# Kernel optimization log

Measured on AMD Instinct MI355X. Metric: run time of the kernel, lower is better.

The kernel has to match this reference:

```python
"""One inference step of a 2-layer hybrid streaming encoder (chunk-causal, CHUNK = 64 frames).

Per layer (pre-RMSNorm before each sub-layer, plain residual adds):
  x += 1/2 * SwiGLU_1(rms(x))                                   (macaron half-step)
  h  = rms(x); z = h @ W_in + b_in   (one combined projection, columns split into
       q | k | v | B | C | h_conv | gate_attn | gate_conv)
  a  = sliding-window (128, whole chunks) GQA with per-head attention sinks, NoPE
  c  = B * dwconv3_causal(C * h_conv)                           (short gated conv)
  x += W_o( sigmoid(gate_attn) * (a @ W_oa) + sigmoid(gate_conv) * (c @ W_oc) )
  x += 1/2 * SwiGLU_2(rms(x))                                   (macaron half-step)
Final RMSNorm.

Chunk-causal attention: a query in chunk c reads every key in chunks c-2, c-1, c.

Inputs:
  x_prompt   (BATCH, SEQ, D_MODEL)        first SEQ frames of new streams (positions 0..SEQ-1)
  x_sample   (DEC_BATCH, DEC_SEQ, D_MODEL) next frames (positions PAST_LEN..PAST_LEN+DEC_SEQ-1)
  cache_k, cache_v (DEPTH, DEC_BATCH, WIN_KEEP, N_KV_HEADS, HEAD_DIM), WIN_KEEP = min(WINDOW, PAST_LEN):
             K/V rows of positions PAST_LEN-WIN_KEEP..PAST_LEN-1
  state_conv (DEPTH, DEC_BATCH, CONV_WIDTH-1, D_CONV): last conv-input rows (C * h_conv)
  followed by the weights (stacked over DEPTH).
Returns the tuple
  (y_prompt      (BATCH, SEQ, D_MODEL),
   y_sample      (DEC_BATCH, DEC_SEQ, D_MODEL),
   new_k_prompt  (DEPTH, BATCH, WIN_KEEP, N_KV_HEADS, HEAD_DIM),
   new_v_prompt  (DEPTH, BATCH, WIN_KEEP, N_KV_HEADS, HEAD_DIM),
   new_conv_prompt (DEPTH, BATCH, CONV_WIDTH-1, D_CONV),
   new_k_sample  (DEPTH, DEC_BATCH, WIN_KEEP, N_KV_HEADS, HEAD_DIM),
   new_v_sample  (DEPTH, DEC_BATCH, WIN_KEEP, N_KV_HEADS, HEAD_DIM),
   new_conv_sample (DEPTH, DEC_BATCH, CONV_WIDTH-1, D_CONV))
"""
import jax, jax.numpy as jnp
from jax import lax

D_MODEL = 1024
BATCH = 8
SEQ = 8192
DEPTH = 2
DEC_BATCH = 16
DEC_SEQ = 32
PAST_LEN = 1024

CHUNK = 64
N_HEADS = 16
N_KV_HEADS = 2
HEAD_DIM = 64
GROUP = N_HEADS // N_KV_HEADS
Q_DIM = N_HEADS * HEAD_DIM
KV_DIM = N_KV_HEADS * HEAD_DIM
WINDOW = 128
WIN_CHUNKS = WINDOW // CHUNK
SPAN = (WIN_CHUNKS + 1) * CHUNK
D_CONV = D_MODEL
CONV_WIDTH = 3
D_FF = 2816
EPS = 1e-6
ATTN_SCALE = HEAD_DIM ** -0.5
SPLITS = (Q_DIM, KV_DIM, KV_DIM, D_CONV, D_CONV, D_CONV, D_MODEL, D_MODEL)
N_IN = sum(SPLITS)
SPLIT_AT = tuple(sum(SPLITS[:i + 1]) for i in range(len(SPLITS) - 1))


def rms_norm(x, g):
    xf = x.astype(jnp.float32)
    y = xf * lax.rsqrt(jnp.mean(xf * xf, axis=-1, keepdims=True) + EPS)
    return (y * g.astype(jnp.float32)).astype(x.dtype)


def half_ffn(x, g, w_gate, w_up, w_down):
    h = rms_norm(x, g)
    return x + 0.5 * ((jax.nn.silu(h @ w_gate) * (h @ w_up)) @ w_down)


def mixer_inputs(x, g, w_in, b_in):
    h = rms_norm(x, g)
    return jnp.split(h @ w_in + b_in, SPLIT_AT, axis=-1)


def sink_softmax(s, sink):
    m = jnp.maximum(jnp.max(s, axis=-1, keepdims=True), sink)
    e = jnp.exp(s - m)
    return e / (jnp.sum(e, axis=-1, keepdims=True) + jnp.exp(sink - m))


def banded_sink_attention(q, k, v, sinks):
    b, n = q.shape[:2]
    nc = n // CHUNK
    qc = q.reshape(b, nc, CHUNK, N_KV_HEADS, GROUP, HEAD_DIM)

    def windows(t):
        tp = jnp.pad(t.reshape(b, n, N_KV_HEADS, HEAD_DIM),
                     ((0, 0), (WIN_CHUNKS * CHUNK, 0), (0, 0), (0, 0)))
        tp = tp.reshape(b, nc + WIN_CHUNKS, CHUNK, N_KV_HEADS, HEAD_DIM)
        return jnp.concatenate([tp[:, i:i + nc] for i in range(WIN_CHUNKS + 1)], axis=2)

    kw, vw = windows(k), windows(v)
    s = jnp.einsum('bcqhgd,bcjhd->bchgqj', qc, kw,
                   preferred_element_type=jnp.float32) * ATTN_SCALE
    key_chunk = jnp.arange(nc)[:, None] - WIN_CHUNKS + jnp.arange(SPAN)[None, :] // CHUNK
    s = jnp.where((key_chunk >= 0)[None, :, None, None, None, :], s, -jnp.inf)
    sink = sinks.astype(jnp.float32).reshape(1, 1, N_KV_HEADS, GROUP, 1, 1)
    p = sink_softmax(s, sink).astype(vw.dtype)
    o = jnp.einsum('bchgqj,bcjhd->bcqhgd', p, vw)
    return o.reshape(b, n, Q_DIM)


def sample_sink_attention(q, k_all, v_all, sinks):
    b, n = q.shape[:2]
    qs = q.reshape(b, n, N_KV_HEADS, GROUP, HEAD_DIM)
    s = jnp.einsum('bqhgd,bjhd->bhgqj', qs, k_all,
                   preferred_element_type=jnp.float32) * ATTN_SCALE
    sink = sinks.astype(jnp.float32).reshape(1, N_KV_HEADS, GROUP, 1, 1)
    p = sink_softmax(s, sink).astype(v_all.dtype)
    o = jnp.einsum('bhgqj,bjhd->bqhgd', p, v_all)
    return o.reshape(b, n, Q_DIM)


def causal_dwconv(up, w, n):
    out = up[:, 0:n] * w[0]
    for j in range(1, CONV_WIDTH):
        out = out + up[:, j:j + n] * w[j]
    return out


def merge_branches(attn, conv, g_attn, g_conv, w_o_attn, w_o_conv, w_o):
    m = jax.nn.sigmoid(g_attn) * (attn @ w_o_attn) + jax.nn.sigmoid(g_conv) * (conv @ w_o_conv)
    return m @ w_o


def setup_inputs(seed: int = 0) -> dict:
    key = jax.random.key(seed)
    ks = jax.random.split(key, 24)

    def nrm(k, shape, scale):
        return jax.random.normal(k, shape, jnp.float32) * scale

    win_keep = min(WINDOW, PAST_LEN)
    return {
        "x_prompt": nrm(ks[0], (BATCH, SEQ, D_MODEL), 1.0),
        "x_sample": nrm(ks[1], (DEC_BATCH, DEC_SEQ, D_MODEL), 1.0),
        "cache_k": nrm(ks[2], (DEPTH, DEC_BATCH, win_keep, N_KV_HEADS, HEAD_DIM), 1.0),
        "cache_v": nrm(ks[3], (DEPTH, DEC_BATCH, win_keep, N_KV_HEADS, HEAD_DIM), 1.0),
        "state_conv": nrm(ks[4], (DEPTH, DEC_BATCH, CONV_WIDTH - 1, D_CONV), 1.0),
        "norm_ffn1": 1.0 + nrm(ks[5], (DEPTH, D_MODEL), 0.05),
        "w1_gate": nrm(ks[6], (DEPTH, D_MODEL, D_FF), D_MODEL ** -0.5),
        "w1_up": nrm(ks[7], (DEPTH, D_MODEL, D_FF), D_MODEL ** -0.5),
        "w1_down": nrm(ks[8], (DEPTH, D_FF, D_MODEL), D_FF ** -0.5),
        "norm_mix": 1.0 + nrm(ks[9], (DEPTH, D_MODEL), 0.05),
        "w_in": nrm(ks[10], (DEPTH, D_MODEL, N_IN), D_MODEL ** -0.5),
        "b_in": nrm(ks[11], (DEPTH, N_IN), 0.02),
        "sinks": nrm(ks[12], (DEPTH, N_HEADS), 0.5),
        "conv_w": nrm(ks[13], (DEPTH, CONV_WIDTH, D_CONV), CONV_WIDTH ** -0.5),
        "w_o_attn": nrm(ks[14], (DEPTH, Q_DIM, D_MODEL), Q_DIM ** -0.5),
        "w_o_conv": nrm(ks[15], (DEPTH, D_CONV, D_MODEL), D_CONV ** -0.5),
        "w_o": nrm(ks[16], (DEPTH, D_MODEL, D_MODEL), D_MODEL ** -0.5),
        "norm_ffn2": 1.0 + nrm(ks[17], (DEPTH, D_MODEL), 0.05),
        "w2_gate": nrm(ks[18], (DEPTH, D_MODEL, D_FF), D_MODEL ** -0.5),
        "w2_up": nrm(ks[19], (DEPTH, D_MODEL, D_FF), D_MODEL ** -0.5),
        "w2_down": nrm(ks[20], (DEPTH, D_FF, D_MODEL), D_FF ** -0.5),
        "norm_final": 1.0 + nrm(ks[21], (D_MODEL,), 0.05),
    }


def reference(x_prompt, x_sample, cache_k, cache_v, state_conv,
              norm_ffn1, w1_gate, w1_up, w1_down,
              norm_mix, w_in, b_in, sinks, conv_w, w_o_attn, w_o_conv, w_o,
              norm_ffn2, w2_gate, w2_up, w2_down, norm_final):
    xp, xs = x_prompt, x_sample
    n_p, n_s = xp.shape[1], xs.shape[1]
    keep_s = cache_k.shape[2]
    keep_p = min(WINDOW, n_p)
    kp_l, vp_l, cp_l, ks_l, vs_l, cs_l = [], [], [], [], [], []
    for l in range(DEPTH):
        xp = half_ffn(xp, norm_ffn1[l], w1_gate[l], w1_up[l], w1_down[l])
        xs = half_ffn(xs, norm_ffn1[l], w1_gate[l], w1_up[l], w1_down[l])

        q, k, v, b_gate, c_gate, h_conv, g_attn, g_conv = mixer_inputs(xp, norm_mix[l], w_in[l], b_in[l])
        attn = banded_sink_attention(q, k, v, sinks[l])
        u = c_gate * h_conv
        up = jnp.pad(u, ((0, 0), (CONV_WIDTH - 1, 0), (0, 0)))
        conv = b_gate * causal_dwconv(up, conv_w[l], n_p)
        xp = xp + merge_branches(attn, conv, g_attn, g_conv, w_o_attn[l], w_o_conv[l], w_o[l])
        bp = xp.shape[0]
        kp_l.append(k[:, n_p - keep_p:].reshape(bp, keep_p, N_KV_HEADS, HEAD_DIM))
        vp_l.append(v[:, n_p - keep_p:].reshape(bp, keep_p, N_KV_HEADS, HEAD_DIM))
        cp_l.append(u[:, n_p - (CONV_WIDTH - 1):])

        q, k, v, b_gate, c_gate, h_conv, g_attn, g_conv = mixer_inputs(xs, norm_mix[l], w_in[l], b_in[l])
        bs = xs.shape[0]
        k_all = jnp.concatenate([cache_k[l], k.reshape(bs, n_s, N_KV_HEADS, HEAD_DIM)], axis=1)
        v_all = jnp.concatenate([cache_v[l], v.reshape(bs, n_s, N_KV_HEADS, HEAD_DIM)], axis=1)
        attn = sample_sink_attention(q, k_all, v_all, sinks[l])
        u = c_gate * h_conv
        up = jnp.concatenate([state_conv[l], u], axis=1)
        conv = b_gate * causal_dwconv(up, conv_w[l], n_s)
        xs = xs + merge_branches(attn, conv, g_attn, g_conv, w_o_attn[l], w_o_conv[l], w_o[l])
        ks_l.append(k_all[:, -keep_s:])
        vs_l.append(v_all[:, -keep_s:])
        cs_l.append(up[:, -(CONV_WIDTH - 1):])

        xp = half_ffn(xp, norm_ffn2[l], w2_gate[l], w2_up[l], w2_down[l])
        xs = half_ffn(xs, norm_ffn2[l], w2_gate[l], w2_up[l], w2_down[l])

    y_prompt = rms_norm(xp, norm_final)
    y_sample = rms_norm(xs, norm_final)
    return (y_prompt, y_sample, jnp.stack(kp_l), jnp.stack(vp_l), jnp.stack(cp_l),
            jnp.stack(ks_l), jnp.stack(vs_l), jnp.stack(cs_l))
```

## Files before the change

### kernel.hip

```cpp
#include <hip/hip_runtime.h>
#include <hip/hip_cooperative_groups.h>
#include <cstdio>
#include <cstdint>
namespace cg = cooperative_groups;

constexpr int DM = 1024, DFF = 2816, NIN = 6400;
constexpr int NB = 8, SEQ = 8192, SBAT = 16, SSEQ = 32;
constexpr int MP = NB * SEQ, MS = SBAT * SSEQ, MT = MP + MS;
constexpr float EPS = 1e-6f, LOG2E = 1.4426950408889634f;
constexpr float QSCALE = 0.125f * LOG2E;

typedef float f32x2_t __attribute__((ext_vector_type(2)));
typedef __bf16 bf16x2_t __attribute__((ext_vector_type(2)));
__device__ __forceinline__ unsigned cvtpk(float lo, float hi) { f32x2_t v = {lo, hi}; bf16x2_t b = __builtin_convertvector(v, bf16x2_t); return __builtin_bit_cast(unsigned, b); }
__device__ __forceinline__ float bflo(unsigned w) { return __uint_as_float(w << 16); }
__device__ __forceinline__ float bfhi(unsigned w) { return __uint_as_float(w & 0xffff0000u); }
__device__ __forceinline__ float fast_sigmoid(float z) { return __builtin_amdgcn_rcpf(1.0f + __builtin_amdgcn_exp2f(-z * LOG2E)); }

namespace pg8 {
#define PG8_LAS __attribute__((address_space(3)))
typedef unsigned short bf16_t;
typedef short bf16x8 __attribute__((ext_vector_type(8)));
typedef float f32x4 __attribute__((ext_vector_type(4)));
typedef unsigned u32x4 __attribute__((ext_vector_type(4)));
// ... 228 lines not shown
            PG8_LDB(B1, 1, 1); PG8_STAGE(PG8_SB(1, 0), b3, voffB);
            PG8_BAR; PG8_WAIT_L(0); PG8_MMA(0, 1, At, B1); PG8_BAR;
            PG8_LDA(At, 1, 1); PG8_STAGE(PG8_SA(1, 0), a3, voffA);
            PG8_BAR; PG8_WAIT_L(0); PG8_MMA(1, 0, At, B0); PG8_BAR; PG8_SCHED;
            PG8_STAGE(PG8_SB(1, 1), b3 + hstep, voffB);
            PG8_WAIT_V(6); PG8_BAR; PG8_MMA(1, 1, At, B1); PG8_BAR;
            }
        }
        if constexpr (ALIGN_EPI) { if (wr == 0) PG8_BAR; }
        if constexpr (!Epi::AFTER_DRAIN) { E(acc, cur, wr, wc, fr, fq); S.done(cur); }
        if (!has_next) break;
#pragma unroll
        for (int a = 0; a < 2; ++a)
#pragma unroll
            for (int b = 0; b < 2; ++b)
#pragma unroll
                for (int m = 0; m < 4; ++m)
#pragma unroll
                    for (int n = 0; n < 2; ++n) acc[a][b][m][n] = (f32x4){0.f, 0.f, 0.f, 0.f};
        cur = nxt; cA = nA; cB = nB; ++ui;
        if constexpr (ALIGN_EPI) { if (wr == 1) PG8_BAR; }
    }
    PG8_WAIT_V(0);
    if constexpr (!ALIGN_EPI) { if (wr == 0) PG8_BAR; }
    PG8_BAR;
    if constexpr (Epi::AFTER_DRAIN) { E.fused(acc, cur, wr, wc, fr, fq, lds, wid, lane); S.done(cur); }
#undef PG8_SA
#undef PG8_SB
#undef PG8_STAGE
#undef PG8_LDA
#undef PG8_LDB
#undef PG8_MMA
#undef PG8_WAIT_V
#undef PG8_WAIT_L
#undef PG8_BAR
#undef PG8_SCHED
}
}

#define GAS __attribute__((address_space(1)))
#define LAS __attribute__((address_space(3)))
typedef unsigned short bf16;
typedef float f32x4 __attribute__((ext_vector_type(4)));
typedef float f32x16 __attribute__((ext_vector_type(16)));
typedef unsigned u32x4 __attribute__((ext_vector_type(4)));
typedef short bf16x8 __attribute__((ext_vector_type(8)));
typedef short s16x4 __attribute__((ext_vector_type(4)));
constexpr size_t MiB = 1u << 20;
constexpr size_t WS_SS = 960 * MiB;
constexpr size_t WS_BAR = 2 * MiB;
constexpr size_t WS_BIAS = 3 * MiB;
constexpr size_t WS_W = 4 * MiB;
constexpr size_t E_W1GU = 0, E_W1D = E_W1GU + (size_t)2 * DFF * DM, E_WIN = E_W1D + (size_t)DM * DFF, E_WOA = E_WIN + (size_t)NIN * DM, E_WOC = E_WOA + (size_t)DM * DM,
                 E_WO = E_WOC + (size_t)DM * DM, E_W2GU = E_WO + (size_t)DM * DM, E_W2D = E_W2GU + (size_t)2 * DFF * DM, E_LAYER = E_W2D + (size_t)DM * DFF;
constexpr size_t WS_XB = 116 * MiB;
constexpr size_t ACT = (size_t)MT * DM * 2;
constexpr size_t WS_Q = 246 * MiB, WS_BG = WS_Q + ACT, WS_U = WS_BG + ACT, WS_SA = WS_U + ACT, WS_SC = WS_SA + ACT, WS_KV = WS_SC + ACT, WS_END = WS_KV + (size_t)MT * 256 * 2;
constexpr size_t WS_H = WS_Q;
static_assert(WS_W + 2 * E_LAYER * 2 <= WS_XB && WS_XB + ACT <= WS_Q && WS_H + (size_t)MT * DFF * 2 <= WS_SA && WS_END <= WS_SS && WS_SS + (size_t)7 * MT * 64 <= (size_t)1024 * MiB, "d_ws map");
constexpr size_t O_YP = 0, O_YS = (size_t)MP * DM, O_KP = O_YS + (size_t)MS * DM, O_VP = O_KP + 2 * 8 * 128 * 128, O_CP = O_VP + 2 * 8 * 128 * 128, O_KS = O_CP + 2 * 8 * 2 * 1024,
                 O_VS = O_KS + 2 * 16 * 128 * 128, O_CS = O_VS + 2 * 16 * 128 * 128, O_END = O_CS + 2 * 16 * 2 * 1024;

#ifndef MK_SKIP
#define MK_SKIP 0
#endif
#ifndef MK_DUP
#define MK_DUP 0
#endif
constexpr int NWAVES = 8, NTHR = 512;
constexpr int LDS_BYTES = 135168;

struct Args {
    const float* x_prompt; const float* x_sample; const float* cache_k; const float* cache_v; const float* state_conv;
    const float* norm_ffn1; const float* w1_gate; const float* w1_up; const float* w1_down;
    const float* norm_mix; const float* w_in; const float* b_in; const float* sinks; const float* conv_w; const float* w_o_attn; const float* w_o_conv; const float* w_o;
    const float* norm_ffn2; const float* w2_gate; const float* w2_up; const float* w2_down; const float* norm_final;
    float* out; unsigned char* ws;
};

__device__ __forceinline__ float wave_sum(float v) {
#pragma unroll
    for (int o = 1; o < 64; o <<= 1) v += __shfl_xor(v, o);
    return v;
}
#define LDS_WAIT() asm volatile("s_waitcnt lgkmcnt(0)" ::: "memory")

__device__ __forceinline__ void transpose_item(const float* W, int K, int N, const float* gain, bf16* WT, int dst_row0, LAS float* scr, int k0, int n0, int lane) {
#pragma unroll 8
    for (int i = 0; i < 32; ++i) { const int kk = 2 * i + (lane >> 5); float v = W[(size_t)(k0 + kk) * N + n0 + (lane & 31)]; if (gain) v *= gain[k0 + kk]; scr[kk * 33 + (lane & 31)] = v; }
    LDS_WAIT(); asm volatile("" ::: "memory");
    const int c = lane & 7;
#pragma unroll
    for (int j = 0; j < 4; ++j) { const int n = (lane >> 3) + 8 * j; const LAS float* s = scr + (8 * c) * 33 + n;
        u32x4 o; o.x = cvtpk(s[0 * 33], s[1 * 33]); o.y = cvtpk(s[2 * 33], s[3 * 33]); o.z = cvtpk(s[4 * 33], s[5 * 33]); o.w = cvtpk(s[6 * 33], s[7 * 33]);
        *(u32x4*)(WT + (size_t)(dst_row0 + n) * K + k0 + 8 * c) = o; }
    LDS_WAIT(); asm volatile("" ::: "memory");
}
__device__ __forceinline__ int win_map(int n) {
    if (n < 2304 || n >= 4352) return n;
    if (n < 3328) { const int f = n - 2304; return 2304 + 256 * (f >> 7) + (f & 127); }
    const int f = n - 3328; return 2304 + 256 * (f >> 7) + 128 + (f & 127);
}
__device__ __forceinline__ int gu_map(int f, int up) { return 256 * (f >> 7) + 128 * up + (f & 127); }

__device__ __forceinline__ void prologue(const Args& a, LAS unsigned char* lds, int tid, int lane, int wave) {
    LAS float* scr = (LAS float*)(lds + wave * 16384);
    const int gw = blockIdx.x * NWAVES + wave, NGW = gridDim.x * NWAVES;
    bf16* Wb = (bf16*)(a.ws + WS_W);
    constexpr int I_G = 16 * 88, I_D = 44 * 32, I_IN = 16 * 200, I_O = 16 * 32, I_LAYER = 6 * I_G + I_IN + 3 * I_O;
    static_assert(I_G == I_D, "item counts");
    for (int it = gw; it < 2 * I_LAYER; it += NGW) {
        const int l = it / I_LAYER; int r = it - l * I_LAYER; bf16* Wl = Wb + (size_t)l * E_LAYER;
        if (r < 2 * I_G) { const int up = r >= I_G; if (up) r -= I_G; const int kb = r / 88, nb = r % 88;
            transpose_item((up ? a.w1_up : a.w1_gate) + (size_t)l * DM * DFF, DM, DFF, a.norm_ffn1 + l * DM, Wl + E_W1GU, gu_map(nb * 32, up), scr, kb * 64, nb * 32, lane); continue; } r -= 2 * I_G;
        if (r < I_D) { const int kb = r / 32, nb = r % 32; transpose_item(a.w1_down + (size_t)l * DFF * DM, DFF, DM, nullptr, Wl + E_W1D, nb * 32, scr, kb * 64, nb * 32, lane); continue; } r -= I_D;
        if (r < I_IN) { const int kb = r / 200, nb = r % 200; transpose_item(a.w_in + (size_t)l * DM * NIN, DM, NIN, a.norm_mix + l * DM, Wl + E_WIN, win_map(nb * 32), scr, kb * 64, nb * 32, lane); continue; } r -= I_IN;
        if (r < 3 * I_O) { const int w = r / I_O; r -= w * I_O; const int kb = r / 32, nb = r % 32; const float* src = (w == 0 ? a.w_o_attn : w == 1 ? a.w_o_conv : a.w_o) + (size_t)l * DM * DM;
            transpose_item(src, DM, DM, nullptr, Wl + (w == 0 ? E_WOA : w == 1 ? E_WOC : E_WO), nb * 32, scr, kb * 64, nb * 32, lane); continue; } r -= 3 * I_O;
        if (r < 2 * I_G) { const int up = r >= I_G; if (up) r -= I_G; const int kb = r / 88, nb = r % 88;
            transpose_item((up ? a.w2_up : a.w2_gate) + (size_t)l * DM * DFF, DM, DFF, a.norm_ffn2 + l * DM, Wl + E_W2GU, gu_map(nb * 32, up), scr, kb * 64, nb * 32, lane); continue; } r -= 2 * I_G;
        { const int kb = r / 32, nb = r % 32; transpose_item(a.w2_down + (size_t)l * DFF * DM, DFF, DM, nullptr, Wl + E_W2D, nb * 32, scr, kb * 64, nb * 32, lane); }
    }
    float* ss = (float*)(a.ws + WS_SS); bf16* XB = (bf16*)(a.ws + WS_XB);
    for (int m = gw; m < MT; m += NGW) {
        const float* xr = (m < MP) ? a.x_prompt + (size_t)m * DM : a.x_sample + (size_t)(m - MP) * DM;
        f32x4 v[4]; float s = 0.f;
#pragma unroll
        for (int j = 0; j < 4; ++j) { v[j] = ((const f32x4*)xr)[lane + 64 * j]; s += (v[j].x * v[j].x + v[j].y * v[j].y) + (v[j].z * v[j].z + v[j].w * v[j].w); }
        s = wave_sum(s); if (lane < 16) ss[(size_t)m * 16 + lane] = (lane == 0) ? s : 0.f;
        unsigned long long* o8 = (unsigned long long*)(XB + (size_t)m * DM) + lane;
#pragma unroll
        for (int j = 0; j < 4; ++j) o8[64 * j] = (unsigned long long)cvtpk(v[j].x, v[j].y) | ((unsigned long long)cvtpk(v[j].z, v[j].w) << 32);
    }
    const int gt = blockIdx.x * NTHR + tid, NGT = gridDim.x * NTHR;
    { unsigned* bw = (unsigned*)(a.ws + WS_BAR); for (int i = gt; i < 3456  ; i += NGT) bw[i] = 0u; }
    float* bp = (float*)(a.ws + WS_BIAS);
    for (int i = gt; i < 2 * NIN; i += NGT) { const int l = i / NIN, n = i - l * NIN; bp[l * NIN + win_map(n)] = a.b_in[i]; }
}

constexpr int KS_STRIDE = 144, VT_STRIDE = 408;
constexpr int LDS_KS = 0, LDS_VT = 192 * KS_STRIDE, LDS_WSF = LDS_VT + 64 * VT_STRIDE, ATT_LDS = LDS_WSF + NWAVES * 32 * 4;
constexpr int N_ATT_ITEMS = 32 + NB * 128 * 2;
__device__ __forceinline__ int crow(int r, int hi) { return (r & 3) + 8 * (r >> 2) + 4 * hi; }

__device__ __forceinline__ void attn_item(LAS unsigned char* lds, const bf16* QI, bf16* AO, const bf16* KV, const float* ck, const float* cv, const float* sinks, int item, int tid, int lane, int wave) {
    int qrow0, nqb, blo, bhi, h, sb = 0; long kvrow0 = 0; bool sample;
    if (item < 32) { sample = true; sb = item >> 1; h = item & 1; qrow0 = MP + sb * 32; nqb = 1; blo = 0; bhi = 5; }
    else { sample = false; const int it = item - 32; h = it & 1; const int c = (it >> 1) & 127, b = it >> 8; qrow0 = b * SEQ + c * 64; nqb = 2; blo = c >= 2 ? 0 : 2 * (2 - c); bhi = 6; kvrow0 = (long)b * SEQ + (long)(c - 2) * 64; }
    for (int ch = tid; ch < 1536; ch += NTHR) {
        const int j = ch >> 3, dg = ch & 7, blk = j >> 5;
        if (blk >= blo && blk < bhi) {
            u32x4 kx, vx;
            if (sample && j < 128) {
                const size_t o = ((size_t)(sb * 128 + j)) * 128 + h * 64 + dg * 8;
                const f32x4 k0 = *(const f32x4*)(ck + o), k1 = *(const f32x4*)(ck + o + 4), v0 = *(const f32x4*)(cv + o), v1 = *(const f32x4*)(cv + o + 4);
                kx.x = cvtpk(k0[0], k0[1]); kx.y = cvtpk(k0[2], k0[3]); kx.z = cvtpk(k1[0], k1[1]); kx.w = cvtpk(k1[2], k1[3]);
                vx.x = cvtpk(v0[0], v0[1]); vx.y = cvtpk(v0[2], v0[3]); vx.z = cvtpk(v1[0], v1[1]); vx.w = cvtpk(v1[2], v1[3]);
            } else {
                const long row = sample ? (long)(MP + sb * 32 + (j - 128)) : kvrow0 + j;
                const bf16* p = KV + (size_t)row * 256 + h * 64 + dg * 8;
                kx = *(const u32x4*)p; vx = *(const u32x4*)(p + 128);
            }
            *(LAS u32x4*)(lds + LDS_KS + j * KS_STRIDE + dg * 16) = kx;
            LAS unsigned short* vt = (LAS unsigned short*)(lds + LDS_VT + (dg * 8) * VT_STRIDE + j * 2);
            vt[0 * (VT_STRIDE / 2)] = (unsigned short)(vx.x & 0xffffu); vt[1 * (VT_STRIDE / 2)] = (unsigned short)(vx.x >> 16);
            vt[2 * (VT_STRIDE / 2)] = (unsigned short)(vx.y & 0xffffu); vt[3 * (VT_STRIDE / 2)] = (unsigned short)(vx.y >> 16);
            vt[4 * (VT_STRIDE / 2)] = (unsigned short)(vx.z & 0xffffu); vt[5 * (VT_STRIDE / 2)] = (unsigned short)(vx.z >> 16);
            vt[6 * (VT_STRIDE / 2)] = (unsigned short)(vx.w & 0xffffu); vt[7 * (VT_STRIDE / 2)] = (unsigned short)(vx.w >> 16);
        }
    }
    __syncthreads();
    const int r32 = lane & 31, hi = lane >> 5, head = h * 8 + wave;
    const float sink2 = sinks[head] * LOG2E;
    LAS float* wsf = (LAS float*)(lds + LDS_WSF) + wave * 32;
    for (int qb = 0; qb < nqb; ++qb) {
        const bf16* qp = QI + (size_t)(qrow0 + qb * 32 + r32) * DM + head * 64 + hi * 8;
        bf16x8 qf[4];
#pragma unroll
        for (int d0 = 0; d0 < 4; ++d0) qf[d0] = *(const bf16x8*)(qp + d0 * 16);
        f32x16 s[6];
#pragma unroll
        for (int kvb = 0; kvb < 6; ++kvb) {
            if (kvb >= blo && kvb < bhi) {
                f32x16 acc;
#pragma unroll
                for (int i = 0; i < 16; ++i) acc[i] = 0.f;
#pragma unroll
                for (int d0 = 0; d0 < 4; ++d0) { const bf16x8 kf = *(const LAS bf16x8*)(lds + LDS_KS + (kvb * 32 + r32) * KS_STRIDE + d0 * 32 + hi * 16);
                    acc = __builtin_amdgcn_mfma_f32_32x32x16_bf16(kf, qf[d0], acc, 0, 0, 0); }
                s[kvb] = acc;
            } else {
#pragma unroll
                for (int i = 0; i < 16; ++i) s[kvb][i] = -1e30f;
            }
        }
        float mx = sink2;
#pragma unroll
        for (int kvb = 0; kvb < 6; ++kvb)
#pragma unroll
            for (int i = 0; i < 16; ++i) mx = fmaxf(mx, s[kvb][i]);
        mx = fmaxf(mx, __shfl_xor(mx, 32));
        float sum = 0.f;
#pragma unroll
        for (int kvb = 0; kvb < 6; ++kvb)
#pragma unroll
            for (int i = 0; i < 16; ++i) { const float e = __builtin_amdgcn_exp2f(s[kvb][i] - mx); s[kvb][i] = e; sum += e; }
        sum += __shfl_xor(sum, 32);
        const float l = sum + __builtin_amdgcn_exp2f(sink2 - mx);
        f32x16 o[2];
#pragma unroll
        for (int i = 0; i < 16; ++i) { o[0][i] = 0.f; o[1][i] = 0.f; }
#pragma unroll
        for (int kvb = 0; kvb < 6; ++kvb) {
            if (kvb >= blo && kvb < bhi) {
#pragma unroll
                for (int st = 0; st < 2; ++st) {
                    u32x4 pw; pw.x = cvtpk(s[kvb][8 * st + 0], s[kvb][8 * st + 1]); pw.y = cvtpk(s[kvb][8 * st + 2], s[kvb][8 * st + 3]);
                    pw.z = cvtpk(s[kvb][8 * st + 4], s[kvb][8 * st + 5]); pw.w = cvtpk(s[kvb][8 * st + 6], s[kvb][8 * st + 7]);
                    const bf16x8 pf = __builtin_bit_cast(bf16x8, pw);
#pragma unroll
                    for (int db = 0; db < 2; ++db) {
                        const LAS unsigned char* vp = lds + LDS_VT + (db * 32 + r32) * VT_STRIDE + (kvb * 32 + 16 * st + 4 * hi) * 2;
                        const s16x4 lo = *(const LAS s16x4*)vp, hh = *(const LAS s16x4*)(vp + 16);
                        const bf16x8 vf = __builtin_shufflevector(lo, hh, 0, 1, 2, 3, 4, 5, 6, 7);
                        o[db] = __builtin_amdgcn_mfma_f32_32x32x16_bf16(pf, vf, o[db], 0, 0, 0);
                    }
                }
            }
        }
        if (hi == 0) wsf[r32] = l;
        LDS_WAIT(); __builtin_amdgcn_wave_barrier(); asm volatile("" ::: "memory");
        bf16* op = AO + (size_t)(qrow0 + qb * 32) * DM + head * 64 + r32;
#pragma unroll
        for (int i = 0; i < 16; ++i) {
            const int q = crow(i, hi); const float rl = __builtin_amdgcn_rcpf(wsf[q]);
            const unsigned w0 = cvtpk(o[0][i] * rl, o[1][i] * rl);
            op[(size_t)q * DM] = (unsigned short)(w0 & 0xffffu); op[(size_t)q * DM + 32] = (unsigned short)(w0 >> 16);
        }
        LDS_WAIT(); __builtin_amdgcn_wave_barrier(); asm volatile("" ::: "memory");
    }
    __syncthreads();
}

__device__ __forceinline__ void conv_chunk(bf16* BG, const bf16* U, const float* cw, const float* st  , int chunk, int tid) {
    const int cgp = tid & 127, rsub = tid >> 7, c0 = cgp * 8;
    const int t0 = chunk * 16 + rsub * 4;
    float w[3][8];
#pragma unroll
    for (int j = 0; j < 3; ++j) { const f32x4 a = *(const f32x4*)(cw + j * DM + c0), b = *(const f32x4*)(cw + j * DM + c0 + 4);
#pragma unroll
        for (int e = 0; e < 4; ++e) { w[j][e] = a[e]; w[j][4 + e] = b[e]; } }
    float p2[8], p1[8];
    const int pos = (t0 < MP) ? (t0 & (SEQ - 1)) : ((t0 - MP) & (SSEQ - 1));
    if (pos == 0) {
        if (t0 < MP) {
#pragma unroll
            for (int e = 0; e < 8; ++e) { p2[e] = 0.f; p1[e] = 0.f; }
        } else {
            const float* s0 = st + (size_t)((t0 - MP) / SSEQ) * 2 * DM + c0;
            const f32x4 a = *(const f32x4*)s0, b = *(const f32x4*)(s0 + 4), c = *(const f32x4*)(s0 + DM), d = *(const f32x4*)(s0 + DM + 4);
#pragma unroll
            for (int e = 0; e < 4; ++e) { p2[e] = a[e]; p2[4 + e] = b[e]; p1[e] = c[e]; p1[4 + e] = d[e]; }
        }
    } else {
        const u32x4 a = *(const u32x4*)(U + (size_t)(t0 - 2) * DM + c0), b = *(const u32x4*)(U + (size_t)(t0 - 1) * DM + c0);
        p2[0] = bflo(a.x); p2[1] = bfhi(a.x); p2[2] = bflo(a.y); p2[3] = bfhi(a.y); p2[4] = bflo(a.z); p2[5] = bfhi(a.z); p2[6] = bflo(a.w); p2[7] = bfhi(a.w);
        p1[0] = bflo(b.x); p1[1] = bfhi(b.x); p1[2] = bflo(b.y); p1[3] = bfhi(b.y); p1[4] = bflo(b.z); p1[5] = bfhi(b.z); p1[6] = bflo(b.w); p1[7] = bfhi(b.w);
    }
#pragma unroll
    for (int r = 0; r < 4; ++r) {
        const size_t idx = (size_t)(t0 + r) * DM + c0;
        const u32x4 uu = *(const u32x4*)(U + idx), gg = *(const u32x4*)(BG + idx);
        float cu[8], g[8], o[8];
        cu[0] = bflo(uu.x); cu[1] = bfhi(uu.x); cu[2] = bflo(uu.y); cu[3] = bfhi(uu.y); cu[4] = bflo(uu.z); cu[5] = bfhi(uu.z); cu[6] = bflo(uu.w); cu[7] = bfhi(uu.w);
        g[0] = bflo(gg.x); g[1] = bfhi(gg.x); g[2] = bflo(gg.y); g[3] = bfhi(gg.y); g[4] = bflo(gg.z); g[5] = bfhi(gg.z); g[6] = bflo(gg.w); g[7] = bfhi(gg.w);
#pragma unroll
        for (int e = 0; e < 8; ++e) { o[e] = g[e] * (w[0][e] * p2[e] + w[1][e] * p1[e] + w[2][e] * cu[e]); p2[e] = p1[e]; p1[e] = cu[e]; }
        u32x4 ww; ww.x = cvtpk(o[0], o[1]); ww.y = cvtpk(o[2], o[3]); ww.z = cvtpk(o[4], o[5]); ww.w = cvtpk(o[6], o[7]);
        *(u32x4*)(BG + idx) = ww;
    }
}

__device__ __forceinline__ f32x4 bf4(const bf16* p) { const uint2 w = *(const uint2*)p; return (f32x4){bflo(w.x), bfhi(w.x), bflo(w.y), bfhi(w.y)}; }
__device__ __forceinline__ void state_copies(const Args& a, int l, const bf16* KV, const bf16* U, int gt, int NGT) {
    constexpr int N_KP = 8 * 128 * 128 / 4, N_CP = 8 * 2 * 1024 / 4, N_KS = 16 * 128 * 128 / 4, N_CS = 16 * 2 * 1024 / 4;
    constexpr int TOT = 2 * N_KP + N_CP + 2 * N_KS + N_CS;
    float* out = a.out;
    for (int i = gt; i < TOT; i += NGT) {
        int r = i;
        if (r < 2 * N_KP) { const int v = r >= N_KP; if (v) r -= N_KP; const int e = r * 4, hd = e & 127, j = (e >> 7) & 127, b = e >> 14;
            *(f32x4*)(out + (v ? O_VP : O_KP) + (size_t)l * 8 * 128 * 128 + e) = bf4(KV + (size_t)(b * SEQ + SEQ - 128 + j) * 256 + v * 128 + hd); continue; } r -= 2 * N_KP;
        if (r < N_CP) { const int e = r * 4, c = e & 1023, ii = (e >> 10) & 1, b = e >> 11;
            *(f32x4*)(out + O_CP + (size_t)l * 8 * 2 * 1024 + e) = bf4(U + (size_t)(b * SEQ + SEQ - 2 + ii) * DM + c); continue; } r -= N_CP;
        if (r < 2 * N_KS) { const int v = r >= N_KS; if (v) r -= N_KS; const int e = r * 4, hd = e & 127, j = (e >> 7) & 127, b = e >> 14;
            f32x4 val;
            if (j < 96) val = *(const f32x4*)((v ? a.cache_v : a.cache_k) + ((size_t)(l * 16 + b) * 128 + 32 + j) * 128 + hd);
            else val = bf4(KV + (size_t)(MP + b * SSEQ + j - 96) * 256 + v * 128 + hd);
            *(f32x4*)(out + (v ? O_VS : O_KS) + (size_t)l * 16 * 128 * 128 + e) = val; continue; } r -= 2 * N_KS;
        { const int e = r * 4, c = e & 1023, ii = (e >> 10) & 1, b = e >> 11;
            *(f32x4*)(out + O_CS + (size_t)l * 16 * 2 * 1024 + e) = bf4(U + (size_t)(MP + b * SSEQ + SSEQ - 2 + ii) * DM + c); }
    }
}

#define RLX_AGENT __ATOMIC_RELAXED, __HIP_MEMORY_SCOPE_AGENT
#define XB_TMO      128
#define XB_XCNT(j)  (256  + 64 * (j))
#define XB_XSUB(j)  (1280 + 64 * (j))
#define XB_XGEN(j)  (2304 + 64 * (j))
#define XB_TOP      3328
#define XB_TOPGEN   3392
#define XCD_BAR_WORDS 3456
#define XB_SPIN_CAP (1u << 18)

__device__ __forceinline__ unsigned xb_ld(unsigned* p)              { return __hip_atomic_load(p, __ATOMIC_RELAXED, __HIP_MEMORY_SCOPE_AGENT); }
__device__ __forceinline__ unsigned xb_add(unsigned* p, unsigned v) { return __hip_atomic_fetch_add(p, v, __ATOMIC_RELAXED, __HIP_MEMORY_SCOPE_AGENT); }
__device__ __forceinline__ unsigned xb_xcc_id() { return (unsigned)__builtin_amdgcn_s_getreg((3 << 11) | 20) & 0xFu; }
#define XB_SPIN(cond, bar) do { unsigned _sp = 0; while (cond) { __builtin_amdgcn_s_sleep(1); \
    if ((++_sp & 255u) == 0u) { if (xb_ld(&(bar)[XB_TMO])) break; if (_sp > XB_SPIN_CAP) { atomicAdd(&(bar)[XB_TMO], 1u); break; } } } } while (0)

struct XcdBarrier {
    unsigned* bar; unsigned x;
    volatile LAS unsigned* st;
};

__device__ __forceinline__ XcdBarrier xcd_barrier_post(unsigned* bar, volatile LAS unsigned* st) {
    XcdBarrier b; b.bar = bar; b.x = xb_xcc_id(); b.st = st;
    if (threadIdx.x == 0) (void)xb_add(&bar[XB_XCNT(b.x)], 1u);
    return b;
}
__device__ __forceinline__ void xcd_barrier_complete(unsigned* bar, unsigned x, unsigned& nloc, unsigned& nx) {
    const unsigned G = gridDim.x * gridDim.y * gridDim.z;
    unsigned sum, cnt, mine, sp = 0u;
    for (;;) {
        sum = 0u; cnt = 0u; mine = 0u;
#pragma unroll
        for (unsigned j = 0; j < 16; ++j) { const unsigned c = xb_ld(&bar[XB_XCNT(j)]); sum += c; cnt += (c > 0u) ? 1u : 0u; mine = (j == x) ? c : mine; }
        if (sum == G) break;
        __builtin_amdgcn_s_sleep(1);
        if ((++sp & 255u) == 0u) { if (xb_ld(&bar[XB_TMO])) break; if (sp > XB_SPIN_CAP) { atomicAdd(&bar[XB_TMO], 1u); break; } }
    }
    nloc = mine > 0u ? mine : 1u; nx = cnt > 0u ? cnt : 1u;
}

__device__ __forceinline__ void xcd_barrier(const XcdBarrier& b) {
    asm volatile("s_waitcnt vmcnt(0)" ::: "memory");
    __syncthreads();
    if (threadIdx.x == 0) {
        unsigned* bar = b.bar;
        __builtin_amdgcn_s_waitcnt(0);
        unsigned nloc = b.st[0], nx = b.st[1];
        if (nloc == 0u) { xcd_barrier_complete(bar, b.x, nloc, nx); b.st[0] = nloc; b.st[1] = nx; }
        const unsigned old = xb_add(&bar[XB_XSUB(b.x)], 1u);
        const unsigned gen = old / nloc;
        if (old + 1u == (gen + 1u) * nloc) {
            __builtin_amdgcn_fence(__ATOMIC_RELEASE, "agent");
            asm volatile("s_waitcnt vmcnt(0)" ::: "memory");
            const unsigned og = xb_add(&bar[XB_TOP], 1u);
            const unsigned tg = og / nx;
            if (og + 1u == (tg + 1u) * nx) xb_add(&bar[XB_TOPGEN], 1u);
            else XB_SPIN(xb_ld(&bar[XB_TOPGEN]) == tg, bar);
            __builtin_amdgcn_fence(__ATOMIC_ACQUIRE, "agent");
            xb_add(&bar[XB_XGEN(b.x)], 1u);
            asm volatile("s_waitcnt vmcnt(0)" ::: "memory");
        } else {
            XB_SPIN(xb_ld(&bar[XB_XGEN(b.x)]) == gen, bar);
            __builtin_amdgcn_fence(__ATOMIC_ACQUIRE, "agent");
            asm volatile("s_waitcnt vmcnt(0)" ::: "memory");
        }
    }
    __syncthreads();
}

__device__ __forceinline__ int opaque_tid() { int t = threadIdx.x; asm volatile("" : "+v"(t)); return t; }
__global__ void __launch_bounds__(NTHR, 2) fwd_megakernel(Args a) {
    extern __shared__ __attribute__((aligned(16))) unsigned char lds_raw[];
    LAS unsigned char* lds = (LAS unsigned char*)lds_raw;
    cg::grid_group grid = cg::this_grid();
    volatile LAS unsigned* bar_st = (volatile LAS unsigned*)(lds + 131072 + 64);
    if (threadIdx.x < 2) bar_st[threadIdx.x] = 0u;
    __syncthreads();
    const int G = gridDim.x, bx = blockIdx.x;
    unsigned char* ws = a.ws;
    float* ss = (float*)(ws + WS_SS);
    bf16* XB = (bf16*)(ws + WS_XB); bf16* H = (bf16*)(ws + WS_H);
    bf16 *Q = (bf16*)(ws + WS_Q), *BG = (bf16*)(ws + WS_BG), *U = (bf16*)(ws + WS_U), *SA = (bf16*)(ws + WS_SA), *SC = (bf16*)(ws + WS_SC), *KV = (bf16*)(ws + WS_KV);
    float* xout = a.out;

#if !(MK_SKIP & 1)
    { const int tid = opaque_tid(), lane = tid & 63, wave = __builtin_amdgcn_readfirstlane(tid >> 6); prologue(a, lds, tid, lane, wave);
      if (MK_DUP & 1) { __syncthreads(); prologue(a, lds, tid, lane, wave); } }
#endif
    grid.sync();
    const XcdBarrier bar = xcd_barrier_post((unsigned*)(a.ws + WS_BAR), bar_st);

#pragma nounroll
    for (int l = 0; l < 2; ++l) {
        const bf16* Wl = (const bf16*)(ws + WS_W) + (size_t)l * E_LAYER;
#if !(MK_SKIP & 2)
        { pg8::Gemm g{XB, Wl + E_W1GU, MT, 2 * DFF, DM}; pg8::StaticOrder S; S.init(MT, 2 * DFF, G, bx); pg8::EpiSwiGLU E{H, ss + (size_t)(3 * l) * MT * 16};
          pg8::gemm_phase<pg8::EpiSwiGLU, pg8::StaticOrder, true, true>(lds, g, S, E);
          if (MK_DUP & 2) pg8::gemm_phase<pg8::EpiSwiGLU, pg8::StaticOrder, true, true>(lds, g, S, E); }
#endif
        xcd_barrier(bar);
        if (MK_DUP & 8) xcd_barrier(bar);
#if !(MK_SKIP & 4)
        { pg8::Gemm g{H, Wl + E_W1D, MT, DM, DFF}; pg8::StaticOrder S; S.init(MT, DM, G, bx);
          pg8::EpiResid E{XB, ss + (size_t)(3 * l + 1) * MT * 16, 0.5f};
          pg8::gemm_phase<pg8::EpiResid, pg8::StaticOrder, true, true>(lds, g, S, E); }
#endif
        xcd_barrier(bar);
        if (MK_DUP & 8) xcd_barrier(bar);
#if !(MK_SKIP & 8)
        { pg8::Gemm g{XB, Wl + E_WIN, MT, NIN, DM}; pg8::StaticOrder S; S.init(MT, NIN, G, bx);
          pg8::EpiMixIn E{ss + (size_t)(3 * l + 1) * MT * 16, (const float*)(ws + WS_BIAS) + l * NIN, Q, KV, BG, U, SA, SC};
          pg8::gemm_phase<pg8::EpiMixIn, pg8::StaticOrder, true, true>(lds, g, S, E); }
#endif
        xcd_barrier(bar);
        if (MK_DUP & 8) xcd_barrier(bar);
#if !(MK_SKIP & 16)
        { const int tid = opaque_tid(), lane = tid & 63, wave = __builtin_amdgcn_readfirstlane(tid >> 6);
          const float* ck = a.cache_k + (size_t)l * 16 * 128 * 128; const float* cv = a.cache_v + (size_t)l * 16 * 128 * 128;
          for (int it = bx; it < N_ATT_ITEMS; it += G) attn_item(lds, Q, Q, KV, ck, cv, a.sinks + l * 16, it, tid, lane, wave);
          for (int ch = bx; ch < MT / 16; ch += G) conv_chunk(BG, U, a.conv_w + (size_t)l * 3 * DM, a.state_conv + (size_t)l * 16 * 2 * DM, ch, tid);
          state_copies(a, l, KV, U, bx * NTHR + tid, G * NTHR); }
#endif
        xcd_barrier(bar);
        if (MK_DUP & 8) xcd_barrier(bar);
#if !(MK_SKIP & 32)
        { pg8::Gemm g{Q, Wl + E_WOA, MT, DM, DM}; pg8::StaticOrder S; S.init(MT, DM, G, bx); pg8::EpiGate E{SA, nullptr};
          pg8::gemm_phase<pg8::EpiGate, pg8::StaticOrder, true, true>(lds, g, S, E); }
        { pg8::Gemm g{BG, Wl + E_WOC, MT, DM, DM}; pg8::StaticOrder S; S.init(MT, DM, G, bx); pg8::EpiGate E{SC, SA};
          pg8::gemm_phase<pg8::EpiGate, pg8::StaticOrder, true, true>(lds, g, S, E); }
#endif
        xcd_barrier(bar);
        if (MK_DUP & 8) xcd_barrier(bar);
#if !(MK_SKIP & 64)
        { pg8::Gemm g{SC, Wl + E_WO, MT, DM, DM}; pg8::StaticOrder S; S.init(MT, DM, G, bx);
          pg8::EpiResid E{XB, ss + (size_t)(3 * l + 2) * MT * 16, 1.0f};
          pg8::gemm_phase<pg8::EpiResid, pg8::StaticOrder, true, true>(lds, g, S, E); }
#endif
        xcd_barrier(bar);
        if (MK_DUP & 8) xcd_barrier(bar);
#if !(MK_SKIP & 128)
        { pg8::Gemm g{XB, Wl + E_W2GU, MT, 2 * DFF, DM}; pg8::StaticOrder S; S.init(MT, 2 * DFF, G, bx); pg8::EpiSwiGLU E{H, ss + (size_t)(3 * l + 2) * MT * 16};
          pg8::gemm_phase<pg8::EpiSwiGLU, pg8::StaticOrder, true, true>(lds, g, S, E); }
#endif
        xcd_barrier(bar);
        if (MK_DUP & 8) xcd_barrier(bar);
#if !(MK_SKIP & 256)
        { pg8::Gemm g{H, Wl + E_W2D, MT, DM, DFF}; pg8::StaticOrder S; S.init(MT, DM, G, bx);
          pg8::EpiResid E{XB, ss + (size_t)(3 * l + 3) * MT * 16, 0.5f};
          pg8::gemm_phase<pg8::EpiResid, pg8::StaticOrder, true, true>(lds, g, S, E); }
#endif
        xcd_barrier(bar);
        if (MK_DUP & 8) xcd_barrier(bar);
    }
    { const int tid = opaque_tid(), lane = tid & 63, wave = __builtin_amdgcn_readfirstlane(tid >> 6);
      const int gw = bx * NWAVES + wave, NGW = G * NWAVES; const float* ssf = ss + (size_t)6 * MT * 16;
      f32x4 gv[4];
#pragma unroll
      for (int j = 0; j < 4; ++j) gv[j] = ((const f32x4*)a.norm_final)[lane + 64 * j];
      for (int m = gw; m < MT; m += NGW) { const float rs = pg8::row_rs(ssf, m); f32x4* yr = (f32x4*)(xout + (size_t)m * DM); const uint2* xr = (const uint2*)(XB + (size_t)m * DM);
#pragma unroll
          for (int j = 0; j < 4; ++j) { const uint2 w = xr[lane + 64 * j]; const f32x4 v = (f32x4){bflo(w.x), bfhi(w.x), bflo(w.y), bfhi(w.y)}; yr[lane + 64 * j] = v * rs * gv[j]; } } }
}

extern "C" void kernel_launch(void* const* d_in, const int* in_sizes, int n_in, void* d_out, int out_size, void* d_ws, size_t ws_size, hipStream_t stream) {
    static int grid = 0;
    if (grid == 0) {
        if (n_in != 22 || in_sizes[0] != MP * DM || (size_t)out_size != O_END || ws_size < WS_SS + (size_t)7 * MT * 64) { fprintf(stderr, "kernel_launch: unexpected shapes (n_in %d, in0 %d, out %d, ws %zu)\n", n_in, n_in > 0 ? in_sizes[0] : -1, out_size, ws_size); grid = -1; return; }
        int dev = 0, cus = 0, per_cu = 0;
        hipGetDevice(&dev); hipDeviceGetAttribute(&cus, hipDeviceAttributeMultiprocessorCount, dev);
        if (hipFuncSetAttribute((const void*)fwd_megakernel, hipFuncAttributeMaxDynamicSharedMemorySize, LDS_BYTES) != hipSuccess) { fprintf(stderr, "kernel_launch: hipFuncSetAttribute failed\n"); grid = -1; return; }
        if (hipOccupancyMaxActiveBlocksPerMultiprocessor(&per_cu, (const void*)fwd_megakernel, NTHR, LDS_BYTES) != hipSuccess || per_cu < 1) { fprintf(stderr, "kernel_launch: occupancy query says %d\n", per_cu); per_cu = 1; }
        (void)hipGetLastError();
        grid = cus;
    }
    if (grid < 0) return;
    Args a{};
    a.x_prompt = (const float*)d_in[0]; a.x_sample = (const float*)d_in[1]; a.cache_k = (const float*)d_in[2]; a.cache_v = (const float*)d_in[3]; a.state_conv = (const float*)d_in[4];
    a.norm_ffn1 = (const float*)d_in[5]; a.w1_gate = (const float*)d_in[6]; a.w1_up = (const float*)d_in[7]; a.w1_down = (const float*)d_in[8];
    a.norm_mix = (const float*)d_in[9]; a.w_in = (const float*)d_in[10]; a.b_in = (const float*)d_in[11]; a.sinks = (const float*)d_in[12]; a.conv_w = (const float*)d_in[13];
    a.w_o_attn = (const float*)d_in[14]; a.w_o_conv = (const float*)d_in[15]; a.w_o = (const float*)d_in[16];
    a.norm_ffn2 = (const float*)d_in[17]; a.w2_gate = (const float*)d_in[18]; a.w2_up = (const float*)d_in[19]; a.w2_down = (const float*)d_in[20]; a.norm_final = (const float*)d_in[21];
    a.out = (float*)d_out; a.ws = (unsigned char*)d_ws;
    void* args[] = {&a};
    hipError_t e = hipLaunchCooperativeKernel((const void*)fwd_megakernel, dim3(grid), dim3(NTHR), args, LDS_BYTES, stream);
    if (e != hipSuccess) fprintf(stderr, "kernel_launch: cooperative launch failed: %s (grid %d)\n", hipGetErrorString(e), grid);
}
```

Baseline: 8.204 ms.

## Split sample rows into dedicated small-tile GEMM before prompt GEMM phases

Every GEMM phase now handles the 512 sample-batch rows with a separate small 64-row-tile MFMA routine and its own epilogues, and the main tiled GEMM covers only the prompt rows (MP, not MT). MT is not a multiple of the big tile, so the leftover sample rows produced a partial tail tile in each phase. Routing them through a lightweight path, distributed across blocks, is meant to remove that waste. The trade-off is duplicated epilogue logic, an extra serial small GEMM in each phase before the big one, and per-k-step syncthreads in the simple non-pipelined loop.

```diff
diff --git a/kernel.hip b/kernel.hip
--- a/kernel.hip
+++ b/kernel.hip
@@ -554,6 +554,109 @@
     }
 }
 
+__device__ __forceinline__ int opaque_tid() { int t = threadIdx.x; asm volatile("" : "+v"(t)); return t; }
+
+typedef float f32x4s __attribute__((ext_vector_type(4)));
+__device__ __forceinline__ uint2 pack4(const f32x4s& v) { uint2 w; w.x = cvtpk(v[0], v[1]); w.y = cvtpk(v[2], v[3]); return w; }
+__device__ __forceinline__ f32x4s unpack4(const uint2 w) { return (f32x4s){bflo(w.x), bfhi(w.x), bflo(w.y), bfhi(w.y)}; }
+
+struct SEpiSwiGLU {
+    bf16* H; const float* ss;
+    __device__ __forceinline__ void brows(int sl, int& b0, int& b1) const { b0 = gu_map(32 * sl, 0); b1 = b0 + 128; }
+    __device__ __forceinline__ void operator()(const f32x4s& c0, const f32x4s& c1, int row, int sl, int cw, int rit, int wc2, int fq, LAS float* xch) const {
+        const float rs = pg8::row_rs(ss, row); f32x4s h;
+#pragma unroll
+        for (int e = 0; e < 4; ++e) { const float g = c0[e] * rs, u = c1[e] * rs; h[e] = g * fast_sigmoid(g) * u; }
+        *(uint2*)(H + (size_t)row * DFF + 32 * sl + cw) = pack4(h);
+    }
+};
+struct SEpiResid {
+    bf16* xb; float* ssn; float scale;
+    __device__ __forceinline__ void brows(int sl, int& b0, int& b1) const { b0 = 64 * sl; b1 = b0 + 32; }
+    __device__ __forceinline__ void operator()(const f32x4s& c0, const f32x4s& c1, int row, int sl, int cw, int rit, int wc2, int fq, LAS float* xch) const {
+        bf16* p = xb + (size_t)row * DM + 64 * sl + cw;
+        const f32x4s o0 = unpack4(*(const uint2*)p) + c0 * scale, o1 = unpack4(*(const uint2*)(p + 32)) + c1 * scale;
+        *(uint2*)p = pack4(o0); *(uint2*)(p + 32) = pack4(o1);
+        float sq = (o0[0] * o0[0] + o0[1] * o0[1]) + (o0[2] * o0[2] + o0[3] * o0[3]) + (o1[0] * o1[0] + o1[1] * o1[1]) + (o1[2] * o1[2] + o1[3] * o1[3]);
+        sq += __shfl_xor(sq, 16); sq += __shfl_xor(sq, 32);
+        if (fq == 0) xch[wc2 * 64 + rit] = sq;
+        __syncthreads();
+        if (fq == 0 && wc2 == 0) ssn[(size_t)row * 16 + sl] = xch[rit] + xch[64 + rit];
+    }
+};
+struct SEpiMixIn {
+    const float* ss; const float* bias; bf16 *Q, *KV, *BG, *U, *SA, *SC;
+    __device__ __forceinline__ void brows(int sl, int& b0, int& b1) const {
+        if (sl < 36) { b0 = 64 * sl; b1 = b0 + 32; }
+        else if (sl < 68) { const int f0 = 32 * (sl - 36); b0 = 2304 + 256 * (f0 >> 7) + (f0 & 127); b1 = b0 + 128; }
+        else { b0 = 4352 + 64 * (sl - 68); b1 = b0 + 32; }
+    }
+    __device__ __forceinline__ void operator()(const f32x4s& c0, const f32x4s& c1, int row, int sl, int cw, int rit, int wc2, int fq, LAS float* xch) const {
+        int b0, b1; brows(sl, b0, b1);
+        bf16* dst; int ld, cb, mode; float sc = 1.f;
+        if (sl < 16) { dst = Q; ld = DM; cb = 64 * sl; mode = 0; sc = QSCALE; }
+        else if (sl < 20) { dst = KV; ld = 256; cb = 64 * (sl - 16); mode = 0; }
+        else if (sl < 36) { dst = BG; ld = DM; cb = 64 * (sl - 20); mode = 0; }
+        else if (sl < 68) { dst = U; ld = DM; cb = 32 * (sl - 36); mode = 2; }
+        else if (sl < 84) { dst = SA; ld = DM; cb = 64 * (sl - 68); mode = 1; }
+        else { dst = SC; ld = DM; cb = 64 * (sl - 84); mode = 1; }
+        const float rs = pg8::row_rs(ss, row);
+        f32x4s z0 = c0 * rs + *(const f32x4s*)(bias + b0 + cw), z1 = c1 * rs + *(const f32x4s*)(bias + b1 + cw);
+        bf16* p = dst + (size_t)row * ld + cb + cw;
+        if (mode == 2) { *(uint2*)p = pack4(z0 * z1); }
+        else {
+            if (mode == 1) {
+#pragma unroll
+                for (int e = 0; e < 4; ++e) { z0[e] = fast_sigmoid(z0[e]); z1[e] = fast_sigmoid(z1[e]); }
+            } else { z0 = z0 * sc; z1 = z1 * sc; }
+            *(uint2*)p = pack4(z0); *(uint2*)(p + 32) = pack4(z1);
+        }
+    }
+};
+struct SEpiGate {
+    bf16* Gt; const bf16* ADD;
+    __device__ __forceinline__ void brows(int sl, int& b0, int& b1) const { b0 = 64 * sl; b1 = b0 + 32; }
+    __device__ __forceinline__ void operator()(const f32x4s& c0, const f32x4s& c1, int row, int sl, int cw, int rit, int wc2, int fq, LAS float* xch) const {
+        const size_t idx = (size_t)row * DM + 64 * sl + cw;
+        f32x4s a0 = (f32x4s){0.f, 0.f, 0.f, 0.f}, a1 = a0;
+        if (ADD) { a0 = unpack4(*(const uint2*)(ADD + idx)); a1 = unpack4(*(const uint2*)(ADD + idx + 32)); }
+        const f32x4s g0 = unpack4(*(const uint2*)(Gt + idx)), g1 = unpack4(*(const uint2*)(Gt + idx + 32));
+        *(uint2*)(Gt + idx) = pack4(a0 + g0 * c0); *(uint2*)(Gt + idx + 32) = pack4(a1 + g1 * c1);
+    }
+};
+
+template <class Epi>
+__device__ __forceinline__ void sample_gemm(LAS unsigned char* lds, const bf16* A, const bf16* Bt, int K, int nslices, const Epi& E, int bx, int G) {
+    const int tid = opaque_tid(), lane = tid & 63, wave = __builtin_amdgcn_readfirstlane(tid >> 6), fr = lane & 15, fq = lane >> 4, wr4 = wave >> 1, wc2 = wave & 1;
+    constexpr int RS = 272;
+    LAS unsigned char* As = lds; LAS unsigned char* Bs = lds + 64 * RS; LAS float* xch = (LAS float*)(lds + 2 * 64 * RS);
+    const int srow = tid >> 3, sch = tid & 7, nst = K >> 7, ntasks = nslices * 8;
+    const int pbx = (G % 8 == 0) ? (bx & 7) * (G >> 3) + (bx >> 3) : bx;
+    for (int t = pbx; t < ntasks; t += G) {
+        const int sl = t >> 3, tm = t & 7;
+        int br0, br1; E.brows(sl, br0, br1);
+        const bf16* ag = A + (size_t)(MP + tm * 64 + srow) * K + sch * 8;
+        const bf16* bg = Bt + (size_t)((srow < 32) ? br0 + srow : br1 + (srow - 32)) * K + sch * 8;
+        u32x4 ra0 = *(const u32x4*)ag, ra1 = *(const u32x4*)(ag + 64), rb0 = *(const u32x4*)bg, rb1 = *(const u32x4*)(bg + 64);
+        f32x4s c0 = (f32x4s){0.f, 0.f, 0.f, 0.f}, c1 = c0;
+        for (int s = 0; s < nst; ++s) {
+            __syncthreads();
+            *(LAS u32x4*)(As + srow * RS + sch * 16) = ra0; *(LAS u32x4*)(As + srow * RS + (sch + 8) * 16) = ra1;
+            *(LAS u32x4*)(Bs + srow * RS + sch * 16) = rb0; *(LAS u32x4*)(Bs + srow * RS + (sch + 8) * 16) = rb1;
+            __syncthreads();
+            if (s + 1 < nst) { const int o = (s + 1) * 128; ra0 = *(const u32x4*)(ag + o); ra1 = *(const u32x4*)(ag + o + 64); rb0 = *(const u32x4*)(bg + o); rb1 = *(const u32x4*)(bg + o + 64); }
+#pragma unroll
+            for (int ks = 0; ks < 4; ++ks) {
+                const bf16x8 af = *(const LAS bf16x8*)(As + (wr4 * 16 + fr) * RS + ks * 64 + fq * 16);
+                const bf16x8 bf0 = *(const LAS bf16x8*)(Bs + (wc2 * 16 + fr) * RS + ks * 64 + fq * 16), bf1 = *(const LAS bf16x8*)(Bs + (32 + wc2 * 16 + fr) * RS + ks * 64 + fq * 16);
+                c0 = __builtin_amdgcn_mfma_f32_16x16x32_bf16(bf0, af, c0, 0, 0, 0); c1 = __builtin_amdgcn_mfma_f32_16x16x32_bf16(bf1, af, c1, 0, 0, 0);
+            }
+        }
+        E(c0, c1, MP + tm * 64 + wr4 * 16 + fr, sl, wc2 * 16 + 4 * fq, wr4 * 16 + fr, wc2, fq, xch);
+    }
+    __syncthreads();
+}
+
 #define RLX_AGENT __ATOMIC_RELAXED, __HIP_MEMORY_SCOPE_AGENT
 #define XB_TMO      128
 #define XB_XCNT(j)  (256  + 64 * (j))
@@ -623,7 +726,6 @@
     __syncthreads();
 }
 
-__device__ __forceinline__ int opaque_tid() { int t = threadIdx.x; asm volatile("" : "+v"(t)); return t; }
 __global__ void __launch_bounds__(NTHR, 2) fwd_megakernel(Args a) {
     extern __shared__ __attribute__((aligned(16))) unsigned char lds_raw[];
     LAS unsigned char* lds = (LAS unsigned char*)lds_raw;
@@ -649,21 +751,24 @@
     for (int l = 0; l < 2; ++l) {
         const bf16* Wl = (const bf16*)(ws + WS_W) + (size_t)l * E_LAYER;
 #if !(MK_SKIP & 2)
-        { pg8::Gemm g{XB, Wl + E_W1GU, MT, 2 * DFF, DM}; pg8::StaticOrder S; S.init(MT, 2 * DFF, G, bx); pg8::EpiSwiGLU E{H, ss + (size_t)(3 * l) * MT * 16};
+        { SEpiSwiGLU SE{H, ss + (size_t)(3 * l) * MT * 16}; sample_gemm(lds, XB, Wl + E_W1GU, DM, DFF / 32, SE, bx, G);
+          pg8::Gemm g{XB, Wl + E_W1GU, MP, 2 * DFF, DM}; pg8::StaticOrder S; S.init(MP, 2 * DFF, G, bx); pg8::EpiSwiGLU E{H, ss + (size_t)(3 * l) * MT * 16};
           pg8::gemm_phase<pg8::EpiSwiGLU, pg8::StaticOrder, true, true>(lds, g, S, E);
           if (MK_DUP & 2) pg8::gemm_phase<pg8::EpiSwiGLU, pg8::StaticOrder, true, true>(lds, g, S, E); }
 #endif
         xcd_barrier(bar);
         if (MK_DUP & 8) xcd_barrier(bar);
 #if !(MK_SKIP & 4)
-        { pg8::Gemm g{H, Wl + E_W1D, MT, DM, DFF}; pg8::StaticOrder S; S.init(MT, DM, G, bx);
+        { SEpiResid SE{XB, ss + (size_t)(3 * l + 1) * MT * 16, 0.5f}; sample_gemm(lds, H, Wl + E_W1D, DFF, DM / 64, SE, bx, G);
+          pg8::Gemm g{H, Wl + E_W1D, MP, DM, DFF}; pg8::StaticOrder S; S.init(MP, DM, G, bx);
           pg8::EpiResid E{XB, ss + (size_t)(3 * l + 1) * MT * 16, 0.5f};
           pg8::gemm_phase<pg8::EpiResid, pg8::StaticOrder, true, true>(lds, g, S, E); }
 #endif
         xcd_barrier(bar);
         if (MK_DUP & 8) xcd_barrier(bar);
 #if !(MK_SKIP & 8)
-        { pg8::Gemm g{XB, Wl + E_WIN, MT, NIN, DM}; pg8::StaticOrder S; S.init(MT, NIN, G, bx);
+        { SEpiMixIn SE{ss + (size_t)(3 * l + 1) * MT * 16, (const float*)(ws + WS_BIAS) + l * NIN, Q, KV, BG, U, SA, SC}; sample_gemm(lds, XB, Wl + E_WIN, DM, 100, SE, bx, G);
+          pg8::Gemm g{XB, Wl + E_WIN, MP, NIN, DM}; pg8::StaticOrder S; S.init(MP, NIN, G, bx);
           pg8::EpiMixIn E{ss + (size_t)(3 * l + 1) * MT * 16, (const float*)(ws + WS_BIAS) + l * NIN, Q, KV, BG, U, SA, SC};
           pg8::gemm_phase<pg8::EpiMixIn, pg8::StaticOrder, true, true>(lds, g, S, E); }
 #endif
@@ -679,28 +784,33 @@
         xcd_barrier(bar);
         if (MK_DUP & 8) xcd_barrier(bar);
 #if !(MK_SKIP & 32)
-        { pg8::Gemm g{Q, Wl + E_WOA, MT, DM, DM}; pg8::StaticOrder S; S.init(MT, DM, G, bx); pg8::EpiGate E{SA, nullptr};
+        { SEpiGate SE{SA, nullptr}; sample_gemm(lds, Q, Wl + E_WOA, DM, DM / 64, SE, bx, G);
+          pg8::Gemm g{Q, Wl + E_WOA, MP, DM, DM}; pg8::StaticOrder S; S.init(MP, DM, G, bx); pg8::EpiGate E{SA, nullptr};
           pg8::gemm_phase<pg8::EpiGate, pg8::StaticOrder, true, true>(lds, g, S, E); }
-        { pg8::Gemm g{BG, Wl + E_WOC, MT, DM, DM}; pg8::StaticOrder S; S.init(MT, DM, G, bx); pg8::EpiGate E{SC, SA};
+        { SEpiGate SE{SC, SA}; sample_gemm(lds, BG, Wl + E_WOC, DM, DM / 64, SE, bx, G);
+          pg8::Gemm g{BG, Wl + E_WOC, MP, DM, DM}; pg8::StaticOrder S; S.init(MP, DM, G, bx); pg8::EpiGate E{SC, SA};
           pg8::gemm_phase<pg8::EpiGate, pg8::StaticOrder, true, true>(lds, g, S, E); }
 #endif
         xcd_barrier(bar);
         if (MK_DUP & 8) xcd_barrier(bar);
 #if !(MK_SKIP & 64)
-        { pg8::Gemm g{SC, Wl + E_WO, MT, DM, DM}; pg8::StaticOrder S; S.init(MT, DM, G, bx);
+        { SEpiResid SE{XB, ss + (size_t)(3 * l + 2) * MT * 16, 1.0f}; sample_gemm(lds, SC, Wl + E_WO, DM, DM / 64, SE, bx, G);
+          pg8::Gemm g{SC, Wl + E_WO, MP, DM, DM}; pg8::StaticOrder S; S.init(MP, DM, G, bx);
           pg8::EpiResid E{XB, ss + (size_t)(3 * l + 2) * MT * 16, 1.0f};
           pg8::gemm_phase<pg8::EpiResid, pg8::StaticOrder, true, true>(lds, g, S, E); }
 #endif
         xcd_barrier(bar);
         if (MK_DUP & 8) xcd_barrier(bar);
 #if !(MK_SKIP & 128)
-        { pg8::Gemm g{XB, Wl + E_W2GU, MT, 2 * DFF, DM}; pg8::StaticOrder S; S.init(MT, 2 * DFF, G, bx); pg8::EpiSwiGLU E{H, ss + (size_t)(3 * l + 2) * MT * 16};
+        { SEpiSwiGLU SE{H, ss + (size_t)(3 * l + 2) * MT * 16}; sample_gemm(lds, XB, Wl + E_W2GU, DM, DFF / 32, SE, bx, G);
+          pg8::Gemm g{XB, Wl + E_W2GU, MP, 2 * DFF, DM}; pg8::StaticOrder S; S.init(MP, 2 * DFF, G, bx); pg8::EpiSwiGLU E{H, ss + (size_t)(3 * l + 2) * MT * 16};
           pg8::gemm_phase<pg8::EpiSwiGLU, pg8::StaticOrder, true, true>(lds, g, S, E); }
 #endif
         xcd_barrier(bar);
         if (MK_DUP & 8) xcd_barrier(bar);
 #if !(MK_SKIP & 256)
-        { pg8::Gemm g{H, Wl + E_W2D, MT, DM, DFF}; pg8::StaticOrder S; S.init(MT, DM, G, bx);
+        { SEpiResid SE{XB, ss + (size_t)(3 * l + 3) * MT * 16, 0.5f}; sample_gemm(lds, H, Wl + E_W2D, DFF, DM / 64, SE, bx, G);
+          pg8::Gemm g{H, Wl + E_W2D, MP, DM, DFF}; pg8::StaticOrder S; S.init(MP, DM, G, bx);
           pg8::EpiResid E{XB, ss + (size_t)(3 * l + 3) * MT * 16, 0.5f};
           pg8::gemm_phase<pg8::EpiResid, pg8::StaticOrder, true, true>(lds, g, S, E); }
 #endif
```

Result: faster. 8.000 ms (-2.5%).
